# Performance work log

Measured on AMD Instinct MI355X. Metric: run time of the kernel, lower is better.

Reference implementation:

```python
"""One layer of a hybrid diffusion / flow-matching backbone, run for two request groups with shared weights.

Trunk layer (pre-RMSNorm, adaLN modulation, plain residual adds):
  h = RMSNorm(x) * (1 + scale1) + shift1
  x = x + gate1 * W_o( sigmoid(za) * GQA_attn(h) + sigmoid(zr) * HGRN2_bidir(h) )
  h = RMSNorm(x) * (1 + scale2) + shift2
  x = x + gate2 * ConvFFN(h)
with one combined input projection feeding both token mixers and both merge gates.
Context tokens are modulated by c_ctx and read only context; latent tokens are modulated by c,
attend in one softmax to all latent keys (2-D axial rotary) plus all cached context keys, and
start each HGRN2 direction scan from that direction's final context state.

Inputs:
  x_prompt   (BATCH, SEQ, D_MODEL)            context tokens of new requests
  x_sample   (DEC_BATCH, DEC_SEQ, D_MODEL)    noisy latent tokens (grid width GRID_W)
  c          (DEC_BATCH, D_MODEL)             conditioning vector of the denoising requests
  cache_k    (DEC_BATCH, DEPTH, PAST_LEN, N_KV_HEADS, HEAD_DIM)  normalised context keys
  cache_v    (DEC_BATCH, DEPTH, PAST_LEN, N_KV_HEADS, HEAD_DIM)  context values
  state_hgrn (DEC_BATCH, DEPTH, 2, R_HEADS, R_DK, R_DV)          final context HGRN2 state [fwd, bwd]
  c_ctx (D_MODEL,) and the layer weights.
Outputs (tuple):
  y_prompt       (BATCH, SEQ, D_MODEL)
  y_sample       (DEC_BATCH, DEC_SEQ, D_MODEL)
  new_cache_k    (BATCH, DEPTH, SEQ, N_KV_HEADS, HEAD_DIM)
  new_cache_v    (BATCH, DEPTH, SEQ, N_KV_HEADS, HEAD_DIM)
  new_state_hgrn (BATCH, DEPTH, 2, R_HEADS, R_DK, R_DV)
"""
import jax, jax.numpy as jnp
from jax import lax
import numpy as np

D_MODEL = 1024
BATCH = 16
SEQ = 256
DEPTH = 1
DEC_BATCH = 8
DEC_SEQ = 2048
PAST_LEN = 512

GRID_W = 64
HEAD_DIM = 64
N_HEADS = D_MODEL // HEAD_DIM
N_KV_HEADS = N_HEADS // 4
KV_GROUP = N_HEADS // N_KV_HEADS
ROPE_THETA = 10000.0
Q_BLOCK = 128
R_DK = 128
R_HEADS = D_MODEL // R_DK
R_DV = D_MODEL // R_HEADS
CHUNK = 64
D_FF = 2816
EPS = 1e-6
ATT_W = N_HEADS * HEAD_DIM
KV_W = N_KV_HEADS * HEAD_DIM
REC_K = R_HEADS * R_DK
REC_V = R_HEADS * R_DV
IN_WIDTHS = (ATT_W, KV_W, KV_W, REC_K, REC_K, REC_K, REC_V, REC_V, D_MODEL, D_MODEL)
IN_W = sum(IN_WIDTHS)
IN_SPLITS = tuple(int(s) for s in np.cumsum(IN_WIDTHS)[:-1])


def rmsnorm(x, gain):
    xf = x.astype(jnp.float32)
    y = xf * lax.rsqrt(jnp.mean(xf * xf, axis=-1, keepdims=True) + EPS)
    return (y * gain.astype(jnp.float32)).astype(x.dtype)


def axial_angles(n_tokens):
    rows = n_tokens // GRID_W
    row = jnp.repeat(jnp.arange(rows, dtype=jnp.float32), GRID_W)
    col = jnp.tile(jnp.arange(GRID_W, dtype=jnp.float32), rows)
    half = HEAD_DIM // 2
    inv_freq = 1.0 / (ROPE_THETA ** (jnp.arange(0, half, 2, dtype=jnp.float32) / half))
    return row[:, None] * inv_freq, col[:, None] * inv_freq


def _rotate(xa, ang):
    x1, x2 = jnp.split(xa, 2, axis=-1)
    cos = jnp.cos(ang)[None, :, None, :]
    sin = jnp.sin(ang)[None, :, None, :]
    return jnp.concatenate([x1 * cos - x2 * sin, x1 * sin + x2 * cos], axis=-1)


def apply_axial_rope(x, ang_row, ang_col):
    xf = x.astype(jnp.float32)
    half = HEAD_DIM // 2
    return jnp.concatenate([_rotate(xf[..., :half], ang_row), _rotate(xf[..., half:], ang_col)], axis=-1).astype(x.dtype)


def block_attention(q, k, v):
    B, Lq = q.shape[0], q.shape[1]
    nb = Lq // Q_BLOCK
    qb = q.reshape(B, nb, Q_BLOCK, N_KV_HEADS, KV_GROUP, HEAD_DIM).transpose(1, 0, 2, 3, 4, 5)
    kf = k.astype(jnp.float32)
    vf = v.astype(jnp.float32)
    scale = HEAD_DIM ** -0.5

    def one_block(qblk):
        s = jnp.einsum("bqkgd,bskd->bkgqs", qblk.astype(jnp.float32), kf) * scale
        p = jax.nn.softmax(s, axis=-1)
        return jnp.einsum("bkgqs,bskd->bqkgd", p, vf)

    o = lax.map(one_block, qb)
    return o.transpose(1, 0, 2, 3, 4, 5).reshape(B, Lq, ATT_W).astype(q.dtype)


def chunk_recurrence(q, k, v, g, s0):
    B, L, H, _ = q.shape
    DV = v.shape[-1]
    nc = L // CHUNK

    def to_chunks(a):
        return a.reshape(B, nc, CHUNK, H, a.shape[-1]).transpose(1, 0, 3, 2, 4)

    causal = jnp.tril(jnp.ones((CHUNK, CHUNK), jnp.float32))

    def step(S, inp):
        qc, kc, vc, gc = inp
        b = jnp.cumsum(gc, axis=2)
        b_last = b[:, :, -1:, :]
        q_dec = qc * jnp.exp(b)
        k_dec = kc * jnp.exp(-b)
        scores = jnp.einsum("bhtk,bhsk->bhts", q_dec, k_dec) * causal
        o = jnp.einsum("bhts,bhsv->bhtv", scores, vc) + jnp.einsum("bhtk,bhkv->bhtv", q_dec, S)
        S_new = jnp.exp(b_last[:, :, 0, :])[..., None] * S + jnp.einsum("bhsk,bhsv->bhkv", kc * jnp.exp(b_last - b), vc)
        return S_new, o

    S_fin, o = lax.scan(step, s0.astype(jnp.float32), (to_chunks(q), to_chunks(k), to_chunks(v), to_chunks(g)))
    return o.transpose(1, 0, 3, 2, 4).reshape(B, L, H, DV), S_fin


def token_mixer(h, w_in, w_o, q_gain, k_gain, r_gain, lb, ang_row, ang_col, ctx_k, ctx_v, s0_fwd, s0_bwd):
    B, L, _ = h.shape
    f32 = jnp.float32
    aq, ak, av, rq, rf_fwd, rf_bwd, ri, rg, za, zr = jnp.split(h @ w_in, IN_SPLITS, axis=-1)
    q = rmsnorm(aq.reshape(B, L, N_HEADS, HEAD_DIM), q_gain)
    k = rmsnorm(ak.reshape(B, L, N_KV_HEADS, HEAD_DIM), k_gain)
    v = av.reshape(B, L, N_KV_HEADS, HEAD_DIM)
    if ctx_k is None:
        k_all, v_all = k, v
    else:
        q = apply_axial_rope(q, ang_row, ang_col)
        k = apply_axial_rope(k, ang_row, ang_col)
        k_all = jnp.concatenate([k, ctx_k.astype(k.dtype)], axis=1)
        v_all = jnp.concatenate([v, ctx_v.astype(v.dtype)], axis=1)
    attn = block_attention(q, k_all, v_all)
    rqf = jax.nn.silu(rq.astype(f32)).reshape(B, L, R_HEADS, R_DK) * (R_DK ** -0.5)
    rif = ri.astype(f32).reshape(B, L, R_HEADS, R_DV)

    def gates(zf, lb_d):
        f = lb_d + (1.0 - lb_d) * jax.nn.sigmoid(zf.astype(f32).reshape(B, L, R_HEADS, R_DK))
        return 1.0 - f, jnp.log(f)

    k_f, g_f = gates(rf_fwd, lb[0])
    k_b, g_b = gates(rf_bwd, lb[1])
    if s0_fwd is None:
        s0_fwd = jnp.zeros((B, R_HEADS, R_DK, R_DV), f32)
        s0_bwd = jnp.zeros((B, R_HEADS, R_DK, R_DV), f32)
    o_f, S_f = chunk_recurrence(rqf, k_f, rif, g_f, s0_fwd)
    o_b, S_b = chunk_recurrence(rqf[:, ::-1], k_b[:, ::-1], rif[:, ::-1], g_b[:, ::-1], s0_bwd)
    o_rec = rmsnorm(o_f + o_b[:, ::-1], r_gain) * jax.nn.silu(rg.astype(f32)).reshape(B, L, R_HEADS, R_DV)
    rec = o_rec.reshape(B, L, REC_V).astype(h.dtype)
    merged = jax.nn.sigmoid(za) * attn + jax.nn.sigmoid(zr) * rec
    return merged @ w_o, k, v, S_f, S_b


def conv_ffn(h, w_up, conv_w, conv_b, w_down):
    u = h @ w_up
    up = jnp.pad(u, ((0, 0), (1, 1), (0, 0)))
    u = up[:, :-2] * conv_w[0] + up[:, 1:-1] * conv_w[1] + up[:, 2:] * conv_w[2] + conv_b
    a, b = jnp.split(u, 2, axis=-1)
    return (jax.nn.silu(a) * b) @ w_down


def adaln(cond, w, b):
    mod = (jax.nn.silu(cond) @ w + b).reshape(cond.shape[0], 6, D_MODEL)
    return tuple(mod[:, i][:, None, :] for i in range(6))


def setup_inputs(seed: int = 0) -> dict:
    key = jax.random.key(seed)
    ks = jax.random.split(key, 24)
    d = D_MODEL

    def nrm(k, shape, s):
        return jax.random.normal(k, shape, jnp.float32) * s

    return {
        "x_prompt": nrm(ks[0], (BATCH, SEQ, d), 1.0),
        "x_sample": nrm(ks[1], (DEC_BATCH, DEC_SEQ, d), 1.0),
        "c": nrm(ks[2], (DEC_BATCH, d), 1.0),
        "cache_k": nrm(ks[3], (DEC_BATCH, DEPTH, PAST_LEN, N_KV_HEADS, HEAD_DIM), 1.0),
        "cache_v": nrm(ks[4], (DEC_BATCH, DEPTH, PAST_LEN, N_KV_HEADS, HEAD_DIM), 1.0),
        "state_hgrn": nrm(ks[5], (DEC_BATCH, DEPTH, 2, R_HEADS, R_DK, R_DV), 0.5),
        "c_ctx": nrm(ks[6], (d,), 1.0),
        "ada_w": nrm(ks[7], (DEPTH, d, 6 * d), 0.5 * d ** -0.5),
        "ada_b": nrm(ks[8], (DEPTH, 6 * d), 0.02),
        "norm1": 1.0 + nrm(ks[9], (DEPTH, d), 0.02),
        "norm2": 1.0 + nrm(ks[10], (DEPTH, d), 0.02),
        "w_in": nrm(ks[11], (DEPTH, d, IN_W), d ** -0.5),
        "q_norm": 1.0 + nrm(ks[12], (DEPTH, HEAD_DIM), 0.02),
        "k_norm": 1.0 + nrm(ks[13], (DEPTH, HEAD_DIM), 0.02),
        "hgrn_lb_logits": nrm(ks[14], (2, DEPTH + 1, REC_K), 0.1),
        "hgrn_norm": 1.0 + nrm(ks[15], (DEPTH, R_DV), 0.02),
        "w_o": nrm(ks[16], (DEPTH, d, d), d ** -0.5),
        "w_up": nrm(ks[17], (DEPTH, d, 2 * D_FF), d ** -0.5),
        "conv_w": nrm(ks[18], (DEPTH, 3, 2 * D_FF), 3 ** -0.5),
        "conv_b": nrm(ks[19], (DEPTH, 2 * D_FF), 0.02),
        "w_down": nrm(ks[20], (DEPTH, D_FF, d), D_FF ** -0.5),
        "final_norm": 1.0 + nrm(ks[21], (d,), 0.02),
    }


def reference(x_prompt, x_sample, c, cache_k, cache_v, state_hgrn, c_ctx, ada_w, ada_b, norm1, norm2,
              w_in, q_norm, k_norm, hgrn_lb_logits, hgrn_norm, w_o, w_up, conv_w, conv_b, w_down, final_norm):
    lb_all = jnp.cumsum(jax.nn.softmax(hgrn_lb_logits.astype(jnp.float32), axis=1), axis=1)
    ang_row, ang_col = axial_angles(x_sample.shape[1])
    xp, xs = x_prompt, x_sample
    new_k, new_v, new_s = [], [], []
    for l in range(DEPTH):
        lb = lb_all[:, l].reshape(2, R_HEADS, R_DK)
        sh1, sc1, g1, sh2, sc2, g2 = adaln(c_ctx[None, :], ada_w[l], ada_b[l])
        h = rmsnorm(xp, norm1[l]) * (1.0 + sc1) + sh1
        out, k_c, v_c, s_f, s_b = token_mixer(h, w_in[l], w_o[l], q_norm[l], k_norm[l], hgrn_norm[l], lb,
                                              None, None, None, None, None, None)
        xp = xp + g1 * out
        h = rmsnorm(xp, norm2[l]) * (1.0 + sc2) + sh2
        xp = xp + g2 * conv_ffn(h, w_up[l], conv_w[l], conv_b[l], w_down[l])
        new_k.append(k_c)
        new_v.append(v_c)
        new_s.append(jnp.stack([s_f, s_b], axis=1).astype(xp.dtype))
        sh1, sc1, g1, sh2, sc2, g2 = adaln(c, ada_w[l], ada_b[l])
        h = rmsnorm(xs, norm1[l]) * (1.0 + sc1) + sh1
        out, _, _, _, _ = token_mixer(h, w_in[l], w_o[l], q_norm[l], k_norm[l], hgrn_norm[l], lb,
                                      ang_row, ang_col, cache_k[:, l], cache_v[:, l],
                                      state_hgrn[:, l, 0], state_hgrn[:, l, 1])
        xs = xs + g1 * out
        h = rmsnorm(xs, norm2[l]) * (1.0 + sc2) + sh2
        xs = xs + g2 * conv_ffn(h, w_up[l], conv_w[l], conv_b[l], w_down[l])
    y_prompt = rmsnorm(xp, final_norm)
    y_sample = rmsnorm(xs, final_norm)
    new_cache_k = jnp.stack(new_k, axis=1)
    new_cache_v = jnp.stack(new_v, axis=1)
    new_state_hgrn = jnp.stack(new_s, axis=1)
    return (y_prompt, y_sample, new_cache_k, new_cache_v, new_state_hgrn)
```

## Files before the change

### kernel.hip

```cpp
#include <hip/hip_runtime.h>
#include <hip/hip_cooperative_groups.h>
#include <hip/hip_bf16.h>
#include <cstdio>
#include <cstdint>
#include <cmath>
namespace cg = cooperative_groups;

constexpr int DM = 1024, NPR = 4096  , MTOT = 20480, MH = 10240  ;
constexpr int INW = 8704, DFF = 2816, UPW = 5632;
constexpr int KVP = 256;
constexpr float EPS = 1e-6f;
constexpr float QSCALE = 0.125f * 1.4426950408889634f;

#define GAS __attribute__((address_space(1)))
#define LAS __attribute__((address_space(3)))
typedef unsigned short bf16_t;
typedef float f32x2 __attribute__((ext_vector_type(2)));
typedef unsigned u32x2 __attribute__((ext_vector_type(2)));
typedef float f32x16 __attribute__((ext_vector_type(16)));

__device__ __forceinline__ float bf2f(unsigned short h) { return __uint_as_float(((unsigned)h) << 16); }
__device__ __forceinline__ float bflo(unsigned w) { return __uint_as_float(w << 16); }
__device__ __forceinline__ float bfhi(unsigned w) { return __uint_as_float(w & 0xffff0000u); }
__device__ __forceinline__ float fsigmoid(float x) { return __builtin_amdgcn_rcpf(1.0f + __expf(-x)); }
__device__ __forceinline__ float fsilu(float x) { return x * fsigmoid(x); }
__device__ __forceinline__ unsigned pkh2(float a, float b) { _Float16 ha = (_Float16)a, hb = (_Float16)b; return (unsigned)__builtin_bit_cast(unsigned short, ha) | ((unsigned)__builtin_bit_cast(unsigned short, hb) << 16); }
__device__ __forceinline__ float h2f(unsigned short h) { return (float)__builtin_bit_cast(_Float16, h); }
__device__ __forceinline__ float wave_sum(float v) {
#pragma unroll
    for (int o = 1; o < 64; o <<= 1) v += __shfl_xor(v, o);
    return v;
}
__device__ __forceinline__ int mod_of_row(int grow) { return grow < NPR ? 0 : 1 + ((grow - NPR) >> 11); }
__device__ __forceinline__ int kv_row(int grow, int hf) {
    if (grow < NPR) return grow;
    const int s = grow - NPR, b = s >> 11, t = s & 2047;
    return (hf ? (b - 3) * 2560 : NPR + b * 2560) + t;
}

namespace pg8 {
#define PG8_LAS __attribute__((address_space(3)))
typedef unsigned short bf16_t;
typedef short bf16x8 __attribute__((ext_vector_type(8)));
typedef float f32x4 __attribute__((ext_vector_type(4)));
typedef unsigned u32x4 __attribute__((ext_vector_type(4)));
constexpr int BM = 256, BK = 64, HALF = 128, HTB = HALF * BK * 2  , STAGE_BYTES = 8 * HTB, NXCD = 8, WGM = 8;

__host__ __device__ __forceinline__ int lds_byte(int r, int c) { const int st = (r >> 4) * 2 + (c >> 5), rr = r & 15, cc = c & 31, ob = rr * 64 + cc * 2; return st * 1024 + (ob ^ (((ob >> 9) & 1) << 5)); }
__host__ __device__ __forceinline__ void stage_rc(int b, int& R, int& C) { const int st = b / 1024, sb = b % 1024, swz = sb ^ (((sb >> 9) & 1) << 5); R = (st >> 1) * 16 + swz / 64; C = (st & 1) * 32 + (swz % 64) / 2; }
__host__ __device__ __forceinline__ int perm32(int rho) { const int n = rho >> 4, i = rho & 15; return 8 * (i >> 2) + 4 * n + (i & 3); }

struct Unit { int pm, pn; };
struct Gemm { const bf16_t* A; const bf16_t* Bt; int M, N, K; };

struct StaticOrder {
    int nM, nN, nwg, G, c;
    __host__ __device__ void init(int M, int N, int G_, int c_) { nM = M / BM; nN = N / BM; nwg = nM * nN; G = G_; c = c_; }
    __host__ __device__ bool next(int i, Unit& u) const {
        const long L = (long)i * G + c; if (L >= nwg) return false;
        int wgid = (int)L; { const int q = nwg / NXCD, r = nwg % NXCD, xcd = wgid % NXCD, off = wgid / NXCD; wgid = (xcd < r ? xcd * (q + 1) : r * (q + 1) + (xcd - r) * q) + off; }
        const int nig = WGM * nN, gid = wgid / nig, fm = gid * WGM, gsz = (nM - fm) < WGM ? (nM - fm) : WGM;
        u.pm = fm + ((wgid % nig) % gsz); u.pn = (wgid % nig) / gsz; return true;
    }
    __device__ __forceinline__ void a_ready(const Unit&) const {}
    __device__ __forceinline__ void done(const Unit&) const {}
};

__device__ __forceinline__ unsigned cvt_pk_bf16(float lo, float hi) { unsigned r; asm volatile("v_cvt_pk_bf16_f32 %0, %1, %2" : "=v"(r) : "v"(lo), "v"(hi)); return r; }
__device__ __forceinline__ u32x2 pk4(f32x4 v) { u32x2 w; w.x = cvt_pk_bf16(v[0], v[1]); w.y = cvt_pk_bf16(v[2], v[3]); return w; }

#define EPI_FENCE() asm volatile("" ::: "memory")
struct EpiInProj {
    static constexpr bool PERM = false, AFTER_DRAIN = false;
    bf16_t *Q, *Kb, *Vb, *RQ, *GF, *GB, *RI, *ZA, *PP; float *nck, *ncv; const float *qg, *kg, *lbt; const float* rope; int hf;
    __device__ __forceinline__ void operator()(const f32x4 (&acc)[2][2][4][2], const Unit& u, int wr, int wc, int fr, int fq) const {
        const int T = u.pn;
        const int lrow0 = u.pm * BM + wr * 64 + fr;
        if (T <= 4) {
            const bool isq = T < 4; const float* gain = (isq ? qg : kg) + 4 * fq;
#pragma unroll
            for (int ai = 0; ai < 2; ++ai)
#pragma unroll
                for (int m = 0; m < 4; ++m) {
                    const int lrow = lrow0 + ai * HALF + m * 16, grow = hf * MH + lrow;
                    float ss = 0.f;
#pragma unroll
                    for (int bj = 0; bj < 2; ++bj)
#pragma unroll
                        for (int n = 0; n < 2; ++n) { const f32x4 v = acc[ai][bj][m][n]; ss += (v[0] * v[0] + v[1] * v[1]) + (v[2] * v[2] + v[3] * v[3]); }
                    ss += __shfl_xor(ss, 16); ss += __shfl_xor(ss, 32);
                    const float rs = __builtin_amdgcn_rsqf(ss * (1.0f / 64.0f) + EPS);
                    const bool latent = grow >= NPR;
                    const int t = (grow - NPR) & 2047;
#pragma unroll
                    for (int bj = 0; bj < 2; ++bj) {
                        f32x4 x1 = acc[ai][bj][m][0] * rs * *(const f32x4*)(gain + 32 * bj), x2 = acc[ai][bj][m][1] * rs * *(const f32x4*)(gain + 32 * bj + 16);
                        if (latent) {
                            const int pos = bj ? (t & 63) : (t >> 6);
                            const f32x4 cs0 = *(const f32x4*)(rope + (pos * 16 + 4 * fq) * 2), cs1 = *(const f32x4*)(rope + (pos * 16 + 4 * fq) * 2 + 4);
                            const f32x4 c = {cs0[0], cs0[2], cs1[0], cs1[2]}, s = {cs0[1], cs0[3], cs1[1], cs1[3]};
                            const f32x4 y1 = x1 * c - x2 * s, y2 = x1 * s + x2 * c; x1 = y1; x2 = y2;
                        }
                        if (isq) {
                            bf16_t* qp = Q + (unsigned)(lrow * DM + (4 * T + wc) * 64 + 4 * fq + 32 * bj);
                            *(u32x2*)(qp) = pk4(x1 * QSCALE); *(u32x2*)(qp + 16) = pk4(x2 * QSCALE);
                        } else {
                            bf16_t* kp = Kb + (unsigned)(kv_row(grow, hf) * KVP + wc * 64 + 4 * fq + 32 * bj);
                            *(u32x2*)(kp) = pk4(x1); *(u32x2*)(kp + 16) = pk4(x2);
                            if (!latent) { float* op = nck + (unsigned)(grow * KVP + wc * 64 + 4 * fq + 32 * bj); *(f32x4*)(op) = x1; *(f32x4*)(op + 16) = x2; }
                        }
                    }
// ... 803 lines not shown
#pragma unroll
            for (int r = 0; r < 16; ++r) { const int t = to * 32 + crow(r, hi); G[(size_t)REC_ROW(c, t) * DM + colb + dvo * 32 + r32] = (bf16_t)f2bf(o[r]); }
            float dec[16];
#pragma unroll
            for (int r = 0; r < 16; ++r) dec[r] = *(const LAS float*)(lds + R_DEC + (kb * 32 + crow(r, hi)) * 4);
#pragma unroll
            for (int x = 0; x < 2; ++x)
#pragma unroll
                for (int r = 0; r < 16; ++r) S[x][r] *= dec[r];
#pragma unroll
            for (int ks = 0; ks < 4; ++ks) {
                const pg8::bf16x8 af = *(const LAS pg8::bf16x8*)(lds + R_K2T + (kb * 32 + r32) * 144 + (16 * ks + 8 * hi) * 2);
#pragma unroll
                for (int x = 0; x < 2; ++x) {
                    const pg8::bf16x8 bf = *(const LAS pg8::bf16x8*)(lds + R_VT + ((dvt0 + x) * 32 + r32) * 144 + (16 * ks + 8 * hi) * 2);
                    S[x] = __builtin_amdgcn_mfma_f32_32x32x16_bf16(af, bf, S[x], 0, 0, 0);
                }
            }
        }
        __syncthreads();
        REC_WRITE_ST();
    }
    if (sfin && wr_) {
#pragma unroll
        for (int x = 0; x < 2; ++x)
#pragma unroll
            for (int r = 0; r < 16; ++r) sfin[(size_t)(kb * 32 + crow(r, hi)) * 128 + (dvt0 + x) * 32 + r32] = S[x][r];
    }
#undef REC_WRITE_ST
#undef REC_ROW
#undef REC_LOAD
}

typedef const __attribute__((address_space(4))) Args* KArgs;
#define WSB(off) ((bf16_t*)(ws + (off)))
#define WSF(off) ((float*)(ws + (off)))
__device__ __forceinline__ bf16_t* h1_buf(unsigned char* ws, float* dout, int hfx) { return hfx ? (bf16_t*)(dout + (size_t)MH * DM) : WSB(WS_H); }
__device__ __forceinline__ void do_norm1(KArgs ap, int hfx, int gwb, int ngwb, int lane, bool rows, bool cache) {
    unsigned char* const ws = ap->ws; const float* xp = ap->in[0]; const float* xs = ap->in[1]; const float* adab = ap->in[8]; const float* mod = WSF(WS_MOD);
    bf16_t* Hd = h1_buf(ws, ap->out, hfx); bf16_t* Kb = WSB(WS_K); bf16_t* Vb = WSB(WS_V);
    if (rows) for (int r = gwb; r < MH; r += ngwb) { const int grow = hfx * MH + r; const float* src = grow < NPR ? xp + (size_t)grow * DM : xs + (size_t)(grow - NPR) * DM;
        norm_row<0>(src, ap->in[9], mod + mod_of_row(grow) * 6144, adab, 0, 1024, Hd + (size_t)r * DM, nullptr, lane); }
    const int nb = hfx ? 5 : 3, b0 = hfx ? 3 : 0;
    if (cache) for (int r = gwb; r < 2 * nb * 512; r += ngwb) { const int kv = r / (nb * 512), rr = r % (nb * 512), b = rr >> 9, p = rr & 511;
        const float* src = (kv ? ap->in[4] : ap->in[3]) + ((size_t)(b0 + b) * 512 + p) * KVP + 4 * lane;
        bf16_t* dst = (kv ? Vb : Kb) + (size_t)((hfx ? b * 2560 : NPR + b * 2560) + 2048 + p) * KVP + 4 * lane;
        const pg8::f32x4 v = *(const pg8::f32x4*)src; u32x2 wv; wv.x = pk2(v[0], v[1]); wv.y = pk2(v[2], v[3]); *(u32x2*)dst = wv; }
}
__device__ __forceinline__ void do_final(KArgs ap, int hfx, int gwb, int ngwb, int lane) {
    float* dout = ap->out;
    for (int r = gwb; r < MH; r += ngwb) { float* row = dout + (size_t)(hfx * MH + r) * DM; norm_row<1>(row, ap->in[21], nullptr, nullptr, 0, 0, nullptr, row, lane); }
}

__global__ void __launch_bounds__(NTHR, 2) fwd_mega(Args args) {
    extern __shared__ __attribute__((aligned(16))) unsigned char lds_raw[];
    LAS unsigned char* lds = (LAS unsigned char*)lds_raw;
    const int G = gridDim.x, bx = blockIdx.x, NGW = G * NWAVES;
#define PH_IDS() int tid = threadIdx.x; asm volatile("" : "+v"(tid)); const int lane = tid & 63, wave = __builtin_amdgcn_readfirstlane(tid >> 6), gw = bx * NWAVES + wave; (void)lane; (void)gw; \
    KArgs ap = (KArgs)__builtin_amdgcn_kernarg_segment_ptr(); asm volatile("" : "+s"(ap)); unsigned char* const ws = ap->ws; float* const dout = ap->out; (void)ws; (void)dout;
#define AIN(i) (ap->in[i])
    const int lo = args.ph_lo, hi_ph = args.ph_hi;
    volatile LAS unsigned* bst = (volatile LAS unsigned*)(lds + RING_BYTES + 64);
    if (threadIdx.x < 2) bst[threadIdx.x] = 0u;
    __syncthreads();
    XcdBarrier xbar = xcd_barrier_post((unsigned*)(args.ws + WS_BAR), bst);
    cg::grid_group grid = cg::this_grid();
#ifndef PHMASK
#define PHMASK 0xFFFF
#endif
#define PEN(j) (((PHMASK) >> (j)) & 1)
#ifndef DUPMASK
#define DUPMASK 0
#endif
#define DUP(j) (((DUPMASK) >> (j)) & 1)
#define IN(k) (lo <= (k) && (k) < hi_ph)
#define SEAM(k) do { if (IN(k) && IN((k) + 1)) { if (lo < 0) grid.sync();     xcd_barrier(xbar); } } while (0)

    if (IN(0)) { PH_IDS(); p0_prep(ap, lds, gw, NGW, wave, lane); SEAM(0); }

    if (IN(1)) { PH_IDS(); const int hf = 0; const int rep_ = 0; (void)hf; (void)rep_;

            const float* adab = AIN(8); const float* mod = WSF(WS_MOD);
            do_norm1(ap, 0, gw, NGW, lane, true, true);
            if (hf == 0) { float* modb = WSF(WS_MODB); for (int i = gw * 64 + lane; i < 9 * 6144; i += NGW * 64) modb[i] = mod[i] + adab[i % 6144];
                float* gam = WSF(WS_GAM); const float* n2 = AIN(10); for (int i = gw * 64 + lane; i < 9 * 1024; i += NGW * 64) { const int b = i >> 10, cc = i & 1023; gam[i] = n2[cc] * (1.0f + mod[b * 6144 + 4096 + cc] + adab[4096 + cc]); }
                float* shw = WSF(WS_SHW); const bf16_t* WUP = WSB(WS_WUP);
                for (int p = gw; p < UPW; p += NGW) {
                    const v4u w0 = *(const v4u*)(WUP + (size_t)p * DM + 16 * lane), w1 = *(const v4u*)(WUP + (size_t)p * DM + 16 * lane + 8);
                    float wv[16];
#pragma unroll
                    for (int q = 0; q < 4; ++q) { wv[2 * q] = bflo(w0[q]); wv[2 * q + 1] = bfhi(w0[q]); wv[8 + 2 * q] = bflo(w1[q]); wv[8 + 2 * q + 1] = bfhi(w1[q]); }
                    #pragma unroll 1
                    for (int b = 0; b < 9; ++b) { float s = 0.f;
#pragma unroll
                        for (int q = 0; q < 4; ++q) { const pg8::f32x4 a = *(const pg8::f32x4*)(mod + b * 6144 + 3072 + 16 * lane + 4 * q) + *(const pg8::f32x4*)(adab + 3072 + 16 * lane + 4 * q);
                            s += a[0] * wv[4 * q] + a[1] * wv[4 * q + 1] + a[2] * wv[4 * q + 2] + a[3] * wv[4 * q + 3]; }
                        s = wave_sum(s); if (lane == 0) shw[b * UPW + p] = s; }
                }
            }
            SEAM(1);
    }
    if (IN(2)) { PH_IDS(); const int hf = 0; const int rep_ = 0; (void)hf; (void)rep_;

            pg8::Gemm g{h1_buf(ws, dout, hf), WSB(WS_WIN), MH, INW, DM}; pg8::StaticOrder S; S.init(MH, INW, G, bx);
            float* nck = dout + (size_t)MTOT * DM; float* ncv = nck + (size_t)NPR * KVP;
            pg8::EpiInProj E{WSB(WS_Q), WSB(WS_K), WSB(WS_V), WSB(WS_RQ), WSB(WS_GF), WSB(WS_GB), WSB(WS_RI), WSB(WS_ZA), WSB(WS_PP), nck, ncv, AIN(12), AIN(13), WSF(WS_LBT), WSF(WS_ROPE), hf};
            pg8::gemm_phase<pg8::EpiInProj, pg8::StaticOrder, true, true>(lds, g, S, E);
            { const int rem = ((MH / 256) * (INW / 256)) % G;
              if (bx >= rem) do_norm1(ap, 1, (bx - rem) * NWAVES + wave, (G - rem) * NWAVES, lane, true, false); }
            SEAM(2);
    }
    if (IN(3)) { PH_IDS(); const int hf = 0; const int rep_ = 0; (void)hf; (void)rep_;

            const int nlong = hf ? 80 : 48, nbig = hf ? 640 : 384, nshort = hf ? 0 : 256, nsmall = hf ? 0 : 256;
#ifndef DUPREC
#define DUPREC 0
#endif
#ifndef DUPATT
#define DUPATT 0
#endif
            const int ndl = DUPREC ? nlong : 0, nda = DUPATT ? nbig : 0;
            const int ntot = ndl + nda + nlong + nbig + nshort + nsmall;
            LAS int* slot = (LAS int*)(lds + RING_BYTES); unsigned* ctl = (unsigned*)(ws + WS_CTL);
            bf16_t* Qb = WSB(WS_Q); bf16_t* Kb = WSB(WS_K); bf16_t* Vb = WSB(WS_V); bf16_t* RQ = WSB(WS_RQ); bf16_t* GF = WSB(WS_GF); bf16_t* GB = WSB(WS_GB); bf16_t* RI = WSB(WS_RI);
            float* nst = dout + (size_t)MTOT * DM + 2 * (size_t)NPR * KVP;
            for (;;) {
                __syncthreads();
                if (tid == 0) *slot = (int)atomicAdd(ctl + 64 * hf + ((DUP(2) && rep_ == 0) ? 16 : 0), 1u);
                __syncthreads();
                int it = *slot;
                if (it >= ntot) break;
                bool wr = !(DUP(2) && rep_ == 0);
                if (it < ndl) wr = false; else { it -= ndl; if (it < nda) { wr = false; it += nlong; } else it -= nda; }
                if (it < nlong) {
                    const int b = it >> 4, rh = (it >> 1) & 7, dir = it & 1; const int bglob = hf ? 3 + b : b;
                    rec_scan(lds, RQ, dir ? GB : GF, RI, (hf ? 0 : NPR) + b * 2048, 2048, rh, dir, AIN(5) + (size_t)((bglob * 2 + dir) * 8 + rh) * 16384, nullptr, wr);
                } else if ((it -= nlong) < nbig) {
                    const int gq = it & 3, qb = (it >> 2) & 7, kvh = (it >> 5) & 3, b = it >> 7, h = kvh * 4 + gq;
                    const int lrow0 = (hf ? 0 : NPR) + b * 2048 + qb * 256, kvr0 = (hf ? 0 : NPR) + b * 2560;
                    attn_body::attn_unit<8>((const attn_body::bf16*)(Qb + (size_t)lrow0 * DM + h * 64), (const attn_body::bf16*)(Kb + (size_t)kvr0 * KVP + kvh * 64), (const attn_body::bf16*)(Vb + (size_t)kvr0 * KVP + kvh * 64),
                                            (attn_body::bf16*)(Qb + (size_t)lrow0 * DM + h * 64), 40, (char*)lds_raw, wr);
                } else if ((it -= nbig) < nshort) {
                    const int seq = it >> 4, rh = (it >> 1) & 7, dir = it & 1;
                    rec_scan(lds, RQ, dir ? GB : GF, RI, seq * 256, 256, rh, dir, nullptr, nst + (size_t)((seq * 2 + dir) * 8 + rh) * 16384, wr);
                } else {
// ... 83 lines not shown
                    attn_body::attn_unit<8>((const attn_body::bf16*)(Qb + (size_t)lrow0 * DM + h * 64), (const attn_body::bf16*)(Kb + (size_t)kvr0 * KVP + kvh * 64), (const attn_body::bf16*)(Vb + (size_t)kvr0 * KVP + kvh * 64),
                                            (attn_body::bf16*)(Qb + (size_t)lrow0 * DM + h * 64), 40, (char*)lds_raw, wr);
                } else if ((it -= nbig) < nshort) {
                    const int seq = it >> 4, rh = (it >> 1) & 7, dir = it & 1;
                    rec_scan(lds, RQ, dir ? GB : GF, RI, seq * 256, 256, rh, dir, nullptr, nst + (size_t)((seq * 2 + dir) * 8 + rh) * 16384, wr);
                } else {
                    it -= nshort; const int seq = it >> 4, h = it & 15, kvh = h >> 2;
                    attn_body::attn_unit<8>((const attn_body::bf16*)(Qb + (size_t)(seq * 256) * DM + h * 64), (const attn_body::bf16*)(Kb + (size_t)(seq * 256) * KVP + kvh * 64), (const attn_body::bf16*)(Vb + (size_t)(seq * 256) * KVP + kvh * 64),
                                            (attn_body::bf16*)(Qb + (size_t)(seq * 256) * DM + h * 64), 4, (char*)lds_raw, wr);
                }
            }
            if (DUP(2) && rep_ == 0) xcd_barrier(xbar);
            SEAM(6);
    }
    if (IN(7)) { PH_IDS(); const int hf = 1; const int rep_ = 0; (void)hf; (void)rep_;

            const float* hg = AIN(15); bf16_t* Qb = WSB(WS_Q); bf16_t* ZA = WSB(WS_ZA); bf16_t* GF = WSB(WS_GF); bf16_t* GB = WSB(WS_GB); bf16_t* PP = WSB(WS_PP); bf16_t* H = WSB(WS_H);
            for (int r = gw; r < MH; r += NGW) {
                const size_t off = (size_t)r * DM + 16 * lane;
                v4u o[2], z[2], f[2], bq[2], p[2];
#pragma unroll
                for (int e = 0; e < 2; ++e) { o[e] = *(const v4u*)(Qb + off + 8 * e); z[e] = *(const v4u*)(ZA + off + 8 * e); f[e] = *(const v4u*)(GF + off + 8 * e); bq[e] = *(const v4u*)(GB + off + 8 * e); p[e] = *(const v4u*)(PP + off + 8 * e); }
                float s[16]; float ss = 0.f;
#pragma unroll
                for (int e = 0; e < 2; ++e)
#pragma unroll
                    for (int q = 0; q < 4; ++q) { s[8 * e + 2 * q] = bflo(f[e][q]) + bflo(bq[e][q]); s[8 * e + 2 * q + 1] = bfhi(f[e][q]) + bfhi(bq[e][q]); }
#pragma unroll
                for (int q = 0; q < 16; ++q) ss += s[q] * s[q];
                ss += __shfl_xor(ss, 1); ss += __shfl_xor(ss, 2); ss += __shfl_xor(ss, 4);
                const float rs = __builtin_amdgcn_rsqf(ss * (1.0f / 128.0f) + EPS);
                const int gc = (16 * lane) & 127;
                v4u outw[2];
#pragma unroll
                for (int e = 0; e < 2; ++e)
#pragma unroll
                    for (int q = 0; q < 4; ++q) {
                        const int i0 = 8 * e + 2 * q;
                        const float m0 = bflo(o[e][q]) * bflo(z[e][q]) + bflo(p[e][q]) * (s[i0] * rs * hg[gc + i0]);
                        const float m1 = bfhi(o[e][q]) * bfhi(z[e][q]) + bfhi(p[e][q]) * (s[i0 + 1] * rs * hg[gc + i0 + 1]);
                        outw[e][q] = pk2(m0, m1);
                    }
                *(v4u*)(H + off) = outw[0]; *(v4u*)(H + off + 8) = outw[1];
            }
            SEAM(7);
    }
    if (IN(8)) { PH_IDS(); const int hf = 0; const int rep_ = 0; (void)hf; (void)rep_;

            pg8::Gemm g{WSB(WS_H2), WSB(WS_WUP), MH, UPW, DM}; pg8::StaticOrder S; S.init(MH, UPW, G, bx);
            pg8::EpiUpAct E{WSB(WS_ACT), WSB(WS_U), WSF(WS_ROWSS), WSF(WS_SHW), AIN(18), AIN(19), hf};
            pg8::gemm_phase<pg8::EpiUpAct, pg8::StaticOrder, true, true>(lds, g, S, E);
            SEAM(8);
    }
    if (IN(9)) { PH_IDS(); const int hf = 0; const int rep_ = 0; (void)hf; (void)rep_;

            const float* cw = AIN(18); const float* cb = AIN(19); const bf16_t* EB = WSB(WS_U); bf16_t* ACT = WSB(WS_ACT);
            for (int item = gw; item < (MH / 64) * 2 * 11; item += NGW) {
                const int st = item % 11, re = item / 11, blk = re >> 1, last = re & 1;
                const int lrow = blk * 64 + (last ? 63 : 0), grow = hf * MH + lrow;
                const int t = grow < NPR ? (grow & 255) : ((grow - NPR) & 2047); const int Ls = grow < NPR ? 256 : 2048;
                const int c = (st * 64 + lane) * 4;
                const bool hp = last || t > 0, hn = !last || t < Ls - 1;
                const bf16_t* ecur = EB + (ptrdiff_t)((blk * 4 + (last ? 3 : 0)) * 2) * DFF + c;
                const bf16_t* eprev = EB + (ptrdiff_t)((last ? blk * 4 + 2 : (blk - 1) * 4 + 3) * 2) * DFF + c;
                const bf16_t* enext = EB + (ptrdiff_t)((last ? (blk + 1) * 4 : blk * 4 + 1) * 2) * DFF + c;
                u32x2 pa = {0u, 0u}, pb2 = {0u, 0u}, na = {0u, 0u}, nb = {0u, 0u};
                const u32x2 ca = *(const u32x2*)ecur, cb2 = *(const u32x2*)(ecur + DFF);
                if (hp) { pa = *(const u32x2*)eprev; pb2 = *(const u32x2*)(eprev + DFF); }
                if (hn) { na = *(const u32x2*)enext; nb = *(const u32x2*)(enext + DFF); }
                const pg8::f32x4 wa0 = *(const pg8::f32x4*)(cw + c), wa1 = *(const pg8::f32x4*)(cw + UPW + c), wa2 = *(const pg8::f32x4*)(cw + 2 * UPW + c), ba = *(const pg8::f32x4*)(cb + c);
                const pg8::f32x4 wb0 = *(const pg8::f32x4*)(cw + DFF + c), wb1 = *(const pg8::f32x4*)(cw + UPW + DFF + c), wb2 = *(const pg8::f32x4*)(cw + 2 * UPW + DFF + c), bb = *(const pg8::f32x4*)(cb + DFF + c);
                pg8::f32x4 a, b;
                a[0] = wa0[0] * bflo(pa.x) + wa1[0] * bflo(ca.x) + wa2[0] * bflo(na.x) + ba[0]; a[1] = wa0[1] * bfhi(pa.x) + wa1[1] * bfhi(ca.x) + wa2[1] * bfhi(na.x) + ba[1];
                a[2] = wa0[2] * bflo(pa.y) + wa1[2] * bflo(ca.y) + wa2[2] * bflo(na.y) + ba[2]; a[3] = wa0[3] * bfhi(pa.y) + wa1[3] * bfhi(ca.y) + wa2[3] * bfhi(na.y) + ba[3];
                b[0] = wb0[0] * bflo(pb2.x) + wb1[0] * bflo(cb2.x) + wb2[0] * bflo(nb.x) + bb[0]; b[1] = wb0[1] * bfhi(pb2.x) + wb1[1] * bfhi(cb2.x) + wb2[1] * bfhi(nb.x) + bb[1];
                b[2] = wb0[2] * bflo(pb2.y) + wb1[2] * bflo(cb2.y) + wb2[2] * bflo(nb.y) + bb[2]; b[3] = wb0[3] * bfhi(pb2.y) + wb1[3] * bfhi(cb2.y) + wb2[3] * bfhi(nb.y) + bb[3];
                u32x2 wv; wv.x = pk2(fsilu(a[0]) * b[0], fsilu(a[1]) * b[1]); wv.y = pk2(fsilu(a[2]) * b[2], fsilu(a[3]) * b[3]);
                *(u32x2*)(ACT + (size_t)lrow * DFF + c) = wv;
            }
            SEAM(9);
    }
    if (IN(10)) { PH_IDS(); const int hf = 0; (void)hf;
            const int nun = (MH / 256) * (DM / 256); const int first = nun < G ? nun : 0;
            if (first == 0 || bx < first) {

            pg8::Gemm g{WSB(WS_ACT), WSB(WS_WDN), MH, DM, DFF}; pg8::StaticOrder S; S.init(MH, DM, G, bx);
            pg8::EpiResid E{dout, dout + (size_t)NPR * DM, dout, WSF(WS_MODB), 5120, hf};
            pg8::gemm_phase<pg8::EpiResid, pg8::StaticOrder, true, true>(lds, g, S, E);
            }
            if (bx >= first) {
            { pg8::Gemm g{WSB(WS_H), WSB(WS_WO), MH, DM, DM}; pg8::StaticOrder S; S.init(MH, DM, G - first, bx - first);
              pg8::EpiResidW E{AIN(0), AIN(1), dout, WSF(WS_MODB), WSF(WS_GAM), WSB(WS_H2), WSF(WS_ROWSS), 2048, 1};
              pg8::gemm_phase<pg8::EpiResidW, pg8::StaticOrder, true, true>(lds, g, S, E); }
            }
            SEAM(10);
    }
    if (IN(11)) { PH_IDS(); const int hf = 1; const int rep_ = 0; (void)hf; (void)rep_;

            pg8::Gemm g{WSB(WS_H2), WSB(WS_WUP), MH, UPW, DM}; pg8::StaticOrder S; S.init(MH, UPW, G, bx);
            pg8::EpiUpAct E{WSB(WS_ACT), WSB(WS_U), WSF(WS_ROWSS), WSF(WS_SHW), AIN(18), AIN(19), hf};
            pg8::gemm_phase<pg8::EpiUpAct, pg8::StaticOrder, true, true>(lds, g, S, E);
            { const int rem = ((MH / 256) * (UPW / 256)) % G; if (bx >= rem) do_final(ap, 0, (bx - rem) * NWAVES + wave, (G - rem) * NWAVES, lane); }
            SEAM(11);
    }
    if (IN(12)) { PH_IDS(); const int hf = 1; const int rep_ = 0; (void)hf; (void)rep_;

            const float* cw = AIN(18); const float* cb = AIN(19); const bf16_t* EB = WSB(WS_U); bf16_t* ACT = WSB(WS_ACT);
            for (int item = gw; item < (MH / 64) * 2 * 11; item += NGW) {
                const int st = item % 11, re = item / 11, blk = re >> 1, last = re & 1;
                const int lrow = blk * 64 + (last ? 63 : 0), grow = hf * MH + lrow;
                const int t = grow < NPR ? (grow & 255) : ((grow - NPR) & 2047); const int Ls = grow < NPR ? 256 : 2048;
                const int c = (st * 64 + lane) * 4;
                const bool hp = last || t > 0, hn = !last || t < Ls - 1;
                const bf16_t* ecur = EB + (ptrdiff_t)((blk * 4 + (last ? 3 : 0)) * 2) * DFF + c;
                const bf16_t* eprev = EB + (ptrdiff_t)((last ? blk * 4 + 2 : (blk - 1) * 4 + 3) * 2) * DFF + c;
                const bf16_t* enext = EB + (ptrdiff_t)((last ? (blk + 1) * 4 : blk * 4 + 1) * 2) * DFF + c;
                u32x2 pa = {0u, 0u}, pb2 = {0u, 0u}, na = {0u, 0u}, nb = {0u, 0u};
                const u32x2 ca = *(const u32x2*)ecur, cb2 = *(const u32x2*)(ecur + DFF);
                if (hp) { pa = *(const u32x2*)eprev; pb2 = *(const u32x2*)(eprev + DFF); }
                if (hn) { na = *(const u32x2*)enext; nb = *(const u32x2*)(enext + DFF); }
                const pg8::f32x4 wa0 = *(const pg8::f32x4*)(cw + c), wa1 = *(const pg8::f32x4*)(cw + UPW + c), wa2 = *(const pg8::f32x4*)(cw + 2 * UPW + c), ba = *(const pg8::f32x4*)(cb + c);
                const pg8::f32x4 wb0 = *(const pg8::f32x4*)(cw + DFF + c), wb1 = *(const pg8::f32x4*)(cw + UPW + DFF + c), wb2 = *(const pg8::f32x4*)(cw + 2 * UPW + DFF + c), bb = *(const pg8::f32x4*)(cb + DFF + c);
                pg8::f32x4 a, b;
                a[0] = wa0[0] * bflo(pa.x) + wa1[0] * bflo(ca.x) + wa2[0] * bflo(na.x) + ba[0]; a[1] = wa0[1] * bfhi(pa.x) + wa1[1] * bfhi(ca.x) + wa2[1] * bfhi(na.x) + ba[1];
                a[2] = wa0[2] * bflo(pa.y) + wa1[2] * bflo(ca.y) + wa2[2] * bflo(na.y) + ba[2]; a[3] = wa0[3] * bfhi(pa.y) + wa1[3] * bfhi(ca.y) + wa2[3] * bfhi(na.y) + ba[3];
                b[0] = wb0[0] * bflo(pb2.x) + wb1[0] * bflo(cb2.x) + wb2[0] * bflo(nb.x) + bb[0]; b[1] = wb0[1] * bfhi(pb2.x) + wb1[1] * bfhi(cb2.x) + wb2[1] * bfhi(nb.x) + bb[1];
                b[2] = wb0[2] * bflo(pb2.y) + wb1[2] * bflo(cb2.y) + wb2[2] * bflo(nb.y) + bb[2]; b[3] = wb0[3] * bfhi(pb2.y) + wb1[3] * bfhi(cb2.y) + wb2[3] * bfhi(nb.y) + bb[3];
                u32x2 wv; wv.x = pk2(fsilu(a[0]) * b[0], fsilu(a[1]) * b[1]); wv.y = pk2(fsilu(a[2]) * b[2], fsilu(a[3]) * b[3]);
                *(u32x2*)(ACT + (size_t)lrow * DFF + c) = wv;
            }
            SEAM(12);
    }
    if (IN(13)) { PH_IDS(); const int hf = 1; const int rep_ = 0; (void)hf; (void)rep_;

            pg8::Gemm g{WSB(WS_ACT), WSB(WS_WDN), MH, DM, DFF}; pg8::StaticOrder S; S.init(MH, DM, G, bx);
            pg8::EpiResid E{dout, dout + (size_t)NPR * DM, dout, WSF(WS_MODB), 5120, hf};
            pg8::gemm_phase<pg8::EpiResid, pg8::StaticOrder, true, true>(lds, g, S, E);
            SEAM(13);
    }
    if (IN(14)) { PH_IDS(); do_final(ap, 1, gw, NGW, lane); }
#undef IN
#undef SEAM
}

extern "C" void kernel_launch(void* const* d_in, const int* in_sizes, int n_in, void* d_out, int out_size, void* d_ws, size_t ws_size, hipStream_t stream) {
    static int grid = 0;
    if (grid == 0) {
        if (n_in != 22 || ws_size < WS_END) { fprintf(stderr, "kernel_launch: unexpected n_in %d / ws_size %zu\n", n_in, ws_size); grid = -1; return; }
        int dev = 0, cus = 0, per_cu = 0;
        hipGetDevice(&dev); hipDeviceGetAttribute(&cus, hipDeviceAttributeMultiprocessorCount, dev);
        if (hipFuncSetAttribute((const void*)fwd_mega, hipFuncAttributeMaxDynamicSharedMemorySize, LDS_BYTES) != hipSuccess) { fprintf(stderr, "kernel_launch: hipFuncSetAttribute failed\n"); grid = -1; return; }
        if (hipOccupancyMaxActiveBlocksPerMultiprocessor(&per_cu, (const void*)fwd_mega, NTHR, LDS_BYTES) != hipSuccess || per_cu < 1) { fprintf(stderr, "kernel_launch: occupancy query says %d\n", per_cu); per_cu = 1; }
        (void)hipGetLastError();
        grid = cus;
    }
    if (grid < 0) return;
    hipMemsetAsync((char*)d_ws + WS_CTL, 0, CTL_ZERO_BYTES, stream);
    Args a{};
    for (int i = 0; i < 22; ++i) a.in[i] = (const float*)d_in[i];
    a.out = (float*)d_out; a.ws = (unsigned char*)d_ws;
#if MK_SINGLE
    a.ph_lo = 0; a.ph_hi = N_PHASES;
    void* kargs[] = {&a};
    hipError_t e = hipLaunchCooperativeKernel((const void*)fwd_mega, dim3(grid), dim3(NTHR), kargs, LDS_BYTES, stream);
    if (e != hipSuccess) fprintf(stderr, "kernel_launch: cooperative launch failed: %s (grid %d)\n", hipGetErrorString(e), grid);
#else
    for (int p = 0; p < N_PHASES; ++p) { a.ph_lo = p; a.ph_hi = p + 1; hipLaunchKernelGGL(fwd_mega, dim3(grid), dim3(NTHR), LDS_BYTES, stream, a); }
#endif
}
```

Measured before the change: 1.464 ms.

## Fold conv edge fix-up into down-projection phases to remove grid barriers

Removes the separate edge-row fix-up phases (9 and 12), which each needed their own grid-wide barrier. Each workgroup now recomputes the depthwise-conv boundary rows for the M-panels it will own in the following down-projection GEMM, then does a local sync before the GEMM starts. The trade is redundant recomputation when several workgroups share a panel, and the fix-up now sits serially in front of each GEMM. The change also force-inlines the tile-order helpers and fully unrolls a small modulation loop.

```diff
diff --git a/kernel.hip b/kernel.hip
--- a/kernel.hip
+++ b/kernel.hip
@@ -55,8 +55,8 @@
 
 struct StaticOrder {
     int nM, nN, nwg, G, c;
-    __host__ __device__ void init(int M, int N, int G_, int c_) { nM = M / BM; nN = N / BM; nwg = nM * nN; G = G_; c = c_; }
-    __host__ __device__ bool next(int i, Unit& u) const {
+    __host__ __device__ __forceinline__ void init(int M, int N, int G_, int c_) { nM = M / BM; nN = N / BM; nwg = nM * nN; G = G_; c = c_; }
+    __host__ __device__ __forceinline__ bool next(int i, Unit& u) const {
         const long L = (long)i * G + c; if (L >= nwg) return false;
         int wgid = (int)L; { const int q = nwg / NXCD, r = nwg % NXCD, xcd = wgid % NXCD, off = wgid / NXCD; wgid = (xcd < r ? xcd * (q + 1) : r * (q + 1) + (xcd - r) * q) + off; }
         const int nig = WGM * nN, gid = wgid / nig, fm = gid * WGM, gsz = (nM - fm) < WGM ? (nM - fm) : WGM;
@@ -966,6 +966,68 @@
     for (int r = gwb; r < MH; r += ngwb) { float* row = dout + (size_t)(hfx * MH + r) * DM; norm_row<1>(row, ap->in[21], nullptr, nullptr, 0, 0, nullptr, row, lane); }
 }
 
+__device__ __forceinline__ void fix_edges(KArgs ap, int hf, int blk0, int nblk, int wv0, int nwv, int lane) {
+    unsigned char* const ws = ap->ws;
+    const float* cw = ap->in[18]; const float* cb = ap->in[19]; const bf16_t* EB = WSB(WS_U); bf16_t* ACT = WSB(WS_ACT);
+    for (int item = wv0; item < nblk * 2 * 11; item += nwv) {
+        const int st = item % 11, re = item / 11, blk = blk0 + (re >> 1), last = re & 1;
+                const int lrow = blk * 64 + (last ? 63 : 0), grow = hf * MH + lrow;
+                const int t = grow < NPR ? (grow & 255) : ((grow - NPR) & 2047); const int Ls = grow < NPR ? 256 : 2048;
+                const int c = (st * 64 + lane) * 4;
+                const bool hp = last || t > 0, hn = !last || t < Ls - 1;
+                const bf16_t* ecur = EB + (ptrdiff_t)((blk * 4 + (last ? 3 : 0)) * 2) * DFF + c;
+                const bf16_t* eprev = EB + (ptrdiff_t)((last ? blk * 4 + 2 : (blk - 1) * 4 + 3) * 2) * DFF + c;
+                const bf16_t* enext = EB + (ptrdiff_t)((last ? (blk + 1) * 4 : blk * 4 + 1) * 2) * DFF + c;
+                u32x2 pa = {0u, 0u}, pb2 = {0u, 0u}, na = {0u, 0u}, nb = {0u, 0u};
+                const u32x2 ca = *(const u32x2*)ecur, cb2 = *(const u32x2*)(ecur + DFF);
+                if (hp) { pa = *(const u32x2*)eprev; pb2 = *(const u32x2*)(eprev + DFF); }
+                if (hn) { na = *(const u32x2*)enext; nb = *(const u32x2*)(enext + DFF); }
+                const pg8::f32x4 wa0 = *(const pg8::f32x4*)(cw + c), wa1 = *(const pg8::f32x4*)(cw + UPW + c), wa2 = *(const pg8::f32x4*)(cw + 2 * UPW + c), ba = *(const pg8::f32x4*)(cb + c);
+                const pg8::f32x4 wb0 = *(const pg8::f32x4*)(cw + DFF + c), wb1 = *(const pg8::f32x4*)(cw + UPW + DFF + c), wb2 = *(const pg8::f32x4*)(cw + 2 * UPW + DFF + c), bb = *(const pg8::f32x4*)(cb + DFF + c);
+                pg8::f32x4 a, b;
+                a[0] = wa0[0] * bflo(pa.x) + wa1[0] * bflo(ca.x) + wa2[0] * bflo(na.x) + ba[0]; a[1] = wa0[1] * bfhi(pa.x) + wa1[1] * bfhi(ca.x) + wa2[1] * bfhi(na.x) + ba[1];
+                a[2] = wa0[2] * bflo(pa.y) + wa1[2] * bflo(ca.y) + wa2[2] * bflo(na.y) + ba[2]; a[3] = wa0[3] * bfhi(pa.y) + wa1[3] * bfhi(ca.y) + wa2[3] * bfhi(na.y) + ba[3];
+                b[0] = wb0[0] * bflo(pb2.x) + wb1[0] * bflo(cb2.x) + wb2[0] * bflo(nb.x) + bb[0]; b[1] = wb0[1] * bfhi(pb2.x) + wb1[1] * bfhi(cb2.x) + wb2[1] * bfhi(nb.x) + bb[1];
+                b[2] = wb0[2] * bflo(pb2.y) + wb1[2] * bflo(cb2.y) + wb2[2] * bflo(nb.y) + bb[2]; b[3] = wb0[3] * bfhi(pb2.y) + wb1[3] * bfhi(cb2.y) + wb2[3] * bfhi(nb.y) + bb[3];
+                u32x2 wv; wv.x = pk2(fsilu(a[0]) * b[0], fsilu(a[1]) * b[1]); wv.y = pk2(fsilu(a[2]) * b[2], fsilu(a[3]) * b[3]);
+                *(u32x2*)(ACT + (size_t)lrow * DFF + c) = wv;
+    }
+}
+__device__ __forceinline__ void fix_panel(KArgs ap, int hf, int pm, int wave, int lane) {
+    unsigned char* const ws = ap->ws;
+    const float* cw = ap->in[18]; const float* cb = ap->in[19]; const bf16_t* EB = WSB(WS_U); bf16_t* ACT = WSB(WS_ACT);
+    for (int st = wave; st < 11; st += NWAVES) {
+        const int c = (st * 64 + lane) * 4;
+        const pg8::f32x4 wa0 = *(const pg8::f32x4*)(cw + c), wa1 = *(const pg8::f32x4*)(cw + UPW + c), wa2 = *(const pg8::f32x4*)(cw + 2 * UPW + c), ba = *(const pg8::f32x4*)(cb + c);
+        const pg8::f32x4 wb0 = *(const pg8::f32x4*)(cw + DFF + c), wb1 = *(const pg8::f32x4*)(cw + UPW + DFF + c), wb2 = *(const pg8::f32x4*)(cw + 2 * UPW + DFF + c), bb = *(const pg8::f32x4*)(cb + DFF + c);
+        u32x2 pa[8], pb[8], ca[8], cbv[8], na[8], nb[8];
+#pragma unroll
+        for (int e = 0; e < 8; ++e) {
+            const int blk = pm * 4 + (e >> 1), last = e & 1; const int lrow = blk * 64 + (last ? 63 : 0), grow = hf * MH + lrow;
+            const int t = grow < NPR ? (grow & 255) : ((grow - NPR) & 2047); const int Ls = grow < NPR ? 256 : 2048;
+            const bool hp = last || t > 0, hn = !last || t < Ls - 1;
+            const bf16_t* ecur = EB + (ptrdiff_t)((blk * 4 + (last ? 3 : 0)) * 2) * DFF + c;
+            const bf16_t* eprev = EB + (ptrdiff_t)((last ? blk * 4 + 2 : (blk - 1) * 4 + 3) * 2) * DFF + c;
+            const bf16_t* enext = EB + (ptrdiff_t)((last ? (blk + 1) * 4 : blk * 4 + 1) * 2) * DFF + c;
+            pa[e] = (u32x2){0u, 0u}; pb[e] = (u32x2){0u, 0u}; na[e] = (u32x2){0u, 0u}; nb[e] = (u32x2){0u, 0u};
+            ca[e] = *(const u32x2*)ecur; cbv[e] = *(const u32x2*)(ecur + DFF);
+            if (hp) { pa[e] = *(const u32x2*)eprev; pb[e] = *(const u32x2*)(eprev + DFF); }
+            if (hn) { na[e] = *(const u32x2*)enext; nb[e] = *(const u32x2*)(enext + DFF); }
+        }
+#pragma unroll
+        for (int e = 0; e < 8; ++e) {
+            const int lrow = (pm * 4 + (e >> 1)) * 64 + ((e & 1) ? 63 : 0);
+            pg8::f32x4 a, b;
+            a[0] = wa0[0] * bflo(pa[e].x) + wa1[0] * bflo(ca[e].x) + wa2[0] * bflo(na[e].x) + ba[0]; a[1] = wa0[1] * bfhi(pa[e].x) + wa1[1] * bfhi(ca[e].x) + wa2[1] * bfhi(na[e].x) + ba[1];
+            a[2] = wa0[2] * bflo(pa[e].y) + wa1[2] * bflo(ca[e].y) + wa2[2] * bflo(na[e].y) + ba[2]; a[3] = wa0[3] * bfhi(pa[e].y) + wa1[3] * bfhi(ca[e].y) + wa2[3] * bfhi(na[e].y) + ba[3];
+            b[0] = wb0[0] * bflo(pb[e].x) + wb1[0] * bflo(cbv[e].x) + wb2[0] * bflo(nb[e].x) + bb[0]; b[1] = wb0[1] * bfhi(pb[e].x) + wb1[1] * bfhi(cbv[e].x) + wb2[1] * bfhi(nb[e].x) + bb[1];
+            b[2] = wb0[2] * bflo(pb[e].y) + wb1[2] * bflo(cbv[e].y) + wb2[2] * bflo(nb[e].y) + bb[2]; b[3] = wb0[3] * bfhi(pb[e].y) + wb1[3] * bfhi(cbv[e].y) + wb2[3] * bfhi(nb[e].y) + bb[3];
+            u32x2 wv; wv.x = pk2(fsilu(a[0]) * b[0], fsilu(a[1]) * b[1]); wv.y = pk2(fsilu(a[2]) * b[2], fsilu(a[3]) * b[3]);
+            *(u32x2*)(ACT + (size_t)lrow * DFF + c) = wv;
+        }
+    }
+}
+
 __global__ void __launch_bounds__(NTHR, 2) fwd_mega(Args args) {
     extern __shared__ __attribute__((aligned(16))) unsigned char lds_raw[];
     LAS unsigned char* lds = (LAS unsigned char*)lds_raw;
@@ -1004,7 +1066,7 @@
                     float wv[16];
 #pragma unroll
                     for (int q = 0; q < 4; ++q) { wv[2 * q] = bflo(w0[q]); wv[2 * q + 1] = bfhi(w0[q]); wv[8 + 2 * q] = bflo(w1[q]); wv[8 + 2 * q + 1] = bfhi(w1[q]); }
-                    #pragma unroll 1
+                    #pragma unroll
                     for (int b = 0; b < 9; ++b) { float s = 0.f;
 #pragma unroll
                         for (int q = 0; q < 4; ++q) { const pg8::f32x4 a = *(const pg8::f32x4*)(mod + b * 6144 + 3072 + 16 * lane + 4 * q) + *(const pg8::f32x4*)(adab + 3072 + 16 * lane + 4 * q);
@@ -1194,37 +1256,12 @@
             pg8::gemm_phase<pg8::EpiUpAct, pg8::StaticOrder, true, true>(lds, g, S, E);
             SEAM(8);
     }
-    if (IN(9)) { PH_IDS(); const int hf = 0; const int rep_ = 0; (void)hf; (void)rep_;
-
-            const float* cw = AIN(18); const float* cb = AIN(19); const bf16_t* EB = WSB(WS_U); bf16_t* ACT = WSB(WS_ACT);
-            for (int item = gw; item < (MH / 64) * 2 * 11; item += NGW) {
-                const int st = item % 11, re = item / 11, blk = re >> 1, last = re & 1;
-                const int lrow = blk * 64 + (last ? 63 : 0), grow = hf * MH + lrow;
-                const int t = grow < NPR ? (grow & 255) : ((grow - NPR) & 2047); const int Ls = grow < NPR ? 256 : 2048;
-                const int c = (st * 64 + lane) * 4;
-                const bool hp = last || t > 0, hn = !last || t < Ls - 1;
-                const bf16_t* ecur = EB + (ptrdiff_t)((blk * 4 + (last ? 3 : 0)) * 2) * DFF + c;
-                const bf16_t* eprev = EB + (ptrdiff_t)((last ? blk * 4 + 2 : (blk - 1) * 4 + 3) * 2) * DFF + c;
-                const bf16_t* enext = EB + (ptrdiff_t)((last ? (blk + 1) * 4 : blk * 4 + 1) * 2) * DFF + c;
-                u32x2 pa = {0u, 0u}, pb2 = {0u, 0u}, na = {0u, 0u}, nb = {0u, 0u};
-                const u32x2 ca = *(const u32x2*)ecur, cb2 = *(const u32x2*)(ecur + DFF);
-                if (hp) { pa = *(const u32x2*)eprev; pb2 = *(const u32x2*)(eprev + DFF); }
-                if (hn) { na = *(const u32x2*)enext; nb = *(const u32x2*)(enext + DFF); }
-                const pg8::f32x4 wa0 = *(const pg8::f32x4*)(cw + c), wa1 = *(const pg8::f32x4*)(cw + UPW + c), wa2 = *(const pg8::f32x4*)(cw + 2 * UPW + c), ba = *(const pg8::f32x4*)(cb + c);
-                const pg8::f32x4 wb0 = *(const pg8::f32x4*)(cw + DFF + c), wb1 = *(const pg8::f32x4*)(cw + UPW + DFF + c), wb2 = *(const pg8::f32x4*)(cw + 2 * UPW + DFF + c), bb = *(const pg8::f32x4*)(cb + DFF + c);
-                pg8::f32x4 a, b;
-                a[0] = wa0[0] * bflo(pa.x) + wa1[0] * bflo(ca.x) + wa2[0] * bflo(na.x) + ba[0]; a[1] = wa0[1] * bfhi(pa.x) + wa1[1] * bfhi(ca.x) + wa2[1] * bfhi(na.x) + ba[1];
-                a[2] = wa0[2] * bflo(pa.y) + wa1[2] * bflo(ca.y) + wa2[2] * bflo(na.y) + ba[2]; a[3] = wa0[3] * bfhi(pa.y) + wa1[3] * bfhi(ca.y) + wa2[3] * bfhi(na.y) + ba[3];
-                b[0] = wb0[0] * bflo(pb2.x) + wb1[0] * bflo(cb2.x) + wb2[0] * bflo(nb.x) + bb[0]; b[1] = wb0[1] * bfhi(pb2.x) + wb1[1] * bfhi(cb2.x) + wb2[1] * bfhi(nb.x) + bb[1];
-                b[2] = wb0[2] * bflo(pb2.y) + wb1[2] * bflo(cb2.y) + wb2[2] * bflo(nb.y) + bb[2]; b[3] = wb0[3] * bfhi(pb2.y) + wb1[3] * bfhi(cb2.y) + wb2[3] * bfhi(nb.y) + bb[3];
-                u32x2 wv; wv.x = pk2(fsilu(a[0]) * b[0], fsilu(a[1]) * b[1]); wv.y = pk2(fsilu(a[2]) * b[2], fsilu(a[3]) * b[3]);
-                *(u32x2*)(ACT + (size_t)lrow * DFF + c) = wv;
-            }
-            SEAM(9);
-    }
     if (IN(10)) { PH_IDS(); const int hf = 0; (void)hf;
             const int nun = (MH / 256) * (DM / 256); const int first = nun < G ? nun : 0;
             if (first == 0 || bx < first) {
+                { pg8::StaticOrder S0; S0.init(MH, DM, G, bx); pg8::Unit u0;
+                  for (int i = 0; S0.next(i, u0); ++i) fix_panel(ap, 0, u0.pm, wave, lane);
+                  asm volatile("s_waitcnt vmcnt(0)" ::: "memory"); __syncthreads(); }
 
             pg8::Gemm g{WSB(WS_ACT), WSB(WS_WDN), MH, DM, DFF}; pg8::StaticOrder S; S.init(MH, DM, G, bx);
             pg8::EpiResid E{dout, dout + (size_t)NPR * DM, dout, WSF(WS_MODB), 5120, hf};
@@ -1245,36 +1282,11 @@
             { const int rem = ((MH / 256) * (UPW / 256)) % G; if (bx >= rem) do_final(ap, 0, (bx - rem) * NWAVES + wave, (G - rem) * NWAVES, lane); }
             SEAM(11);
     }
-    if (IN(12)) { PH_IDS(); const int hf = 1; const int rep_ = 0; (void)hf; (void)rep_;
-
-            const float* cw = AIN(18); const float* cb = AIN(19); const bf16_t* EB = WSB(WS_U); bf16_t* ACT = WSB(WS_ACT);
-            for (int item = gw; item < (MH / 64) * 2 * 11; item += NGW) {
-                const int st = item % 11, re = item / 11, blk = re >> 1, last = re & 1;
-                const int lrow = blk * 64 + (last ? 63 : 0), grow = hf * MH + lrow;
-                const int t = grow < NPR ? (grow & 255) : ((grow - NPR) & 2047); const int Ls = grow < NPR ? 256 : 2048;
-                const int c = (st * 64 + lane) * 4;
-                const bool hp = last || t > 0, hn = !last || t < Ls - 1;
-                const bf16_t* ecur = EB + (ptrdiff_t)((blk * 4 + (last ? 3 : 0)) * 2) * DFF + c;
-                const bf16_t* eprev = EB + (ptrdiff_t)((last ? blk * 4 + 2 : (blk - 1) * 4 + 3) * 2) * DFF + c;
-                const bf16_t* enext = EB + (ptrdiff_t)((last ? (blk + 1) * 4 : blk * 4 + 1) * 2) * DFF + c;
-                u32x2 pa = {0u, 0u}, pb2 = {0u, 0u}, na = {0u, 0u}, nb = {0u, 0u};
-                const u32x2 ca = *(const u32x2*)ecur, cb2 = *(const u32x2*)(ecur + DFF);
-                if (hp) { pa = *(const u32x2*)eprev; pb2 = *(const u32x2*)(eprev + DFF); }
-                if (hn) { na = *(const u32x2*)enext; nb = *(const u32x2*)(enext + DFF); }
-                const pg8::f32x4 wa0 = *(const pg8::f32x4*)(cw + c), wa1 = *(const pg8::f32x4*)(cw + UPW + c), wa2 = *(const pg8::f32x4*)(cw + 2 * UPW + c), ba = *(const pg8::f32x4*)(cb + c);
-                const pg8::f32x4 wb0 = *(const pg8::f32x4*)(cw + DFF + c), wb1 = *(const pg8::f32x4*)(cw + UPW + DFF + c), wb2 = *(const pg8::f32x4*)(cw + 2 * UPW + DFF + c), bb = *(const pg8::f32x4*)(cb + DFF + c);
-                pg8::f32x4 a, b;
-                a[0] = wa0[0] * bflo(pa.x) + wa1[0] * bflo(ca.x) + wa2[0] * bflo(na.x) + ba[0]; a[1] = wa0[1] * bfhi(pa.x) + wa1[1] * bfhi(ca.x) + wa2[1] * bfhi(na.x) + ba[1];
-                a[2] = wa0[2] * bflo(pa.y) + wa1[2] * bflo(ca.y) + wa2[2] * bflo(na.y) + ba[2]; a[3] = wa0[3] * bfhi(pa.y) + wa1[3] * bfhi(ca.y) + wa2[3] * bfhi(na.y) + ba[3];
-                b[0] = wb0[0] * bflo(pb2.x) + wb1[0] * bflo(cb2.x) + wb2[0] * bflo(nb.x) + bb[0]; b[1] = wb0[1] * bfhi(pb2.x) + wb1[1] * bfhi(cb2.x) + wb2[1] * bfhi(nb.x) + bb[1];
-                b[2] = wb0[2] * bflo(pb2.y) + wb1[2] * bflo(cb2.y) + wb2[2] * bflo(nb.y) + bb[2]; b[3] = wb0[3] * bfhi(pb2.y) + wb1[3] * bfhi(cb2.y) + wb2[3] * bfhi(nb.y) + bb[3];
-                u32x2 wv; wv.x = pk2(fsilu(a[0]) * b[0], fsilu(a[1]) * b[1]); wv.y = pk2(fsilu(a[2]) * b[2], fsilu(a[3]) * b[3]);
-                *(u32x2*)(ACT + (size_t)lrow * DFF + c) = wv;
-            }
-            SEAM(12);
-    }
     if (IN(13)) { PH_IDS(); const int hf = 1; const int rep_ = 0; (void)hf; (void)rep_;
 
+            { pg8::StaticOrder S0; S0.init(MH, DM, G, bx); pg8::Unit u0;
+              for (int i = 0; S0.next(i, u0); ++i) fix_panel(ap, 1, u0.pm, wave, lane);
+              asm volatile("s_waitcnt vmcnt(0)" ::: "memory"); __syncthreads(); }
             pg8::Gemm g{WSB(WS_ACT), WSB(WS_WDN), MH, DM, DFF}; pg8::StaticOrder S; S.init(MH, DM, G, bx);
             pg8::EpiResid E{dout, dout + (size_t)NPR * DM, dout, WSF(WS_MODB), 5120, hf};
             pg8::gemm_phase<pg8::EpiResid, pg8::StaticOrder, true, true>(lds, g, S, E);
```

Result: no change. 1.447 ms (-1.2%).
